# Performance work log

Measured on AMD Instinct MI355X. Metric: run time of the kernel, lower is better.

The kernel has to match this reference:

```python
"""Hybrid chunk-causal streaming-encoder trunk (interleaved token mixers).

Layer i uses token mixer (i mod 3): 0 = differential attention (NoPE, block-causal
chunk mask), 1 = S5 grouped complex-diagonal state space (ZOH, associative scan, GLU),
2 = multi-scale retention (chunkwise recurrent, rotary, per-head decay).
Every layer: x += mixer(rmsnorm(x)); x += sqrelu_mlp(rmsnorm(x)). Final rmsnorm.

Input  x: (BATCH, SEQ, D_MODEL) float32
Output  : (BATCH, SEQ, D_MODEL)
"""
import math
import jax, jax.numpy as jnp
from jax import lax

D_MODEL = 2048
BATCH = 4
SEQ = 4096
DEPTH = 4

CHUNK = 64
N_MIXERS = 3
EPS = 1e-6
DA_HEAD_DIM = 128
DA_HEADS = D_MODEL // (2 * DA_HEAD_DIM)
DA_VALUE_DIM = 2 * DA_HEAD_DIM
Q_BLOCK = 128
S5_GROUP = 16
S5_GROUPS = D_MODEL // S5_GROUP
S5_STATE = 64
S5_DT_MIN = 0.001
S5_DT_MAX = 0.1
RET_QK_DIM = 256
RET_HEADS = D_MODEL // RET_QK_DIM
RET_V_DIM = 2 * RET_QK_DIM
ROPE_BASE = 10000.0
D_FF = 4 * D_MODEL
N_A = (DEPTH + N_MIXERS - 1) // N_MIXERS
N_B = (DEPTH + N_MIXERS - 2) // N_MIXERS
N_C = DEPTH // N_MIXERS


F32 = jnp.float32


def rmsnorm(x, g):
    xf = x.astype(F32)
    y = xf * lax.rsqrt(jnp.mean(xf * xf, axis=-1, keepdims=True) + EPS)
    return (y * g.astype(F32)).astype(x.dtype)


def rotary(t, pos):
    half = t.shape[-1] // 2
    inv = 1.0 / (ROPE_BASE ** jnp.linspace(0.0, 1.0, half, dtype=F32))
    ang = pos[:, None] * inv[None, :]
    cos = jnp.cos(ang)[None, :, None, :]
    sin = jnp.sin(ang)[None, :, None, :]
    t1, t2 = t[..., :half], t[..., half:]
    return jnp.concatenate([t1 * cos - t2 * sin, t1 * sin + t2 * cos], axis=-1)


def diff_attention(h, w_in, lam_p, subln_g, w_out, lambda_init):
    B, S, D = h.shape
    q, k, v = jnp.split(h @ w_in, 3, axis=-1)
    q = q.reshape(B, S, DA_HEADS, 2, DA_HEAD_DIM).astype(F32) * DA_HEAD_DIM ** -0.5
    k = k.reshape(B, S, DA_HEADS, 2, DA_HEAD_DIM).astype(F32)
    v = v.reshape(B, S, DA_HEADS, DA_VALUE_DIM).astype(F32)
    lp = lam_p.astype(F32)
    lam = jnp.exp(jnp.sum(lp[0] * lp[1])) - jnp.exp(jnp.sum(lp[2] * lp[3])) + lambda_init
    n_blk = S // Q_BLOCK
    k_chunk = jnp.arange(S) // CHUNK
    q_blocks = q.reshape(B, n_blk, Q_BLOCK, DA_HEADS, 2, DA_HEAD_DIM).swapaxes(0, 1)

    def block(args):
        qb, bi = args
        q_chunk = (bi * Q_BLOCK + jnp.arange(Q_BLOCK)) // CHUNK
        mask = k_chunk[None, :] <= q_chunk[:, None]
        s = jnp.einsum('bqhtd,bkhtd->bhtqk', qb, k)
        p = jax.nn.softmax(jnp.where(mask, s, -jnp.inf), axis=-1)
        pd = p[:, :, 0] - lam * p[:, :, 1]
        return jnp.einsum('bhqk,bkhe->bqhe', pd, v)

    o = lax.map(block, (q_blocks, jnp.arange(n_blk)))
    o = o.swapaxes(0, 1).reshape(B, S, DA_HEADS, DA_VALUE_DIM)
    o = o * lax.rsqrt(jnp.mean(o * o, axis=-1, keepdims=True) + EPS)
    o = o * subln_g.astype(F32) * (1.0 - lambda_init)
    return o.reshape(B, S, D).astype(h.dtype) @ w_out


def _scan_combine(first, second):
    a1r, a1i, b1r, b1i = first
    a2r, a2i, b2r, b2i = second
    ar = a2r * a1r - a2i * a1i
    ai = a2r * a1i + a2i * a1r
    br = a2r * b1r - a2i * b1i + b2r
    bi = a2r * b1i + a2i * b1r + b2i
    return (ar, ai, br, bi)


def s5_mixer(h, a_re, a_im, log_dt, b_re, b_im, c_re, c_im, d_skip, w_glu):
    B, S, D = h.shape
    lam_re = a_re.astype(F32)
    lam_im = a_im.astype(F32)
    dt = jnp.exp(log_dt.astype(F32))[:, None]
    mag = jnp.exp(lam_re * dt)
    ab_re = mag * jnp.cos(lam_im * dt)
    ab_im = mag * jnp.sin(lam_im * dt)
    den = lam_re * lam_re + lam_im * lam_im
    nr, ni = ab_re - 1.0, ab_im
    coef_re = (nr * lam_re + ni * lam_im) / den
    coef_im = (ni * lam_re - nr * lam_im) / den
    br, bim = b_re.astype(F32), b_im.astype(F32)
    bb_re = coef_re[..., None] * br - coef_im[..., None] * bim
    bb_im = coef_re[..., None] * bim + coef_im[..., None] * br
    cr, ci = c_re.astype(F32), c_im.astype(F32)
    a_seq_re = jnp.broadcast_to(ab_re, (S, S5_GROUPS, S5_STATE))
    a_seq_im = jnp.broadcast_to(ab_im, (S, S5_GROUPS, S5_STATE))
    u = h.astype(F32).reshape(B, S, S5_GROUPS, S5_GROUP)

    def per_sequence(u_s):
        bu_re = jnp.einsum('sgc,gpc->sgp', u_s, bb_re)
        bu_im = jnp.einsum('sgc,gpc->sgp', u_s, bb_im)
        _, _, x_re, x_im = lax.associative_scan(
            _scan_combine, (a_seq_re, a_seq_im, bu_re, bu_im), axis=0)
        return jnp.einsum('sgp,gcp->sgc', x_re, cr) - jnp.einsum('sgp,gcp->sgc', x_im, ci)

    y = lax.map(per_sequence, u).reshape(B, S, D)
    y = y + d_skip.astype(F32) * h.astype(F32)
    g = jax.nn.gelu(y).astype(h.dtype)
    val, gate = jnp.split(g @ w_glu, 2, axis=-1)
    return val * jax.nn.sigmoid(gate)


def retention_mixer(h, w_in, w_out):
    B, S, D = h.shape
    proj = h @ w_in
    q, k, v, g = jnp.split(proj, [D, 2 * D, 4 * D], axis=-1)
    pos = jnp.arange(S, dtype=F32)
    q = rotary(q.reshape(B, S, RET_HEADS, RET_QK_DIM).astype(F32), pos)
    k = rotary(k.reshape(B, S, RET_HEADS, RET_QK_DIM).astype(F32), pos) * RET_QK_DIM ** -0.5
    v = v.reshape(B, S, RET_HEADS, RET_V_DIM).astype(F32)
    log_gamma = jnp.log(1.0 - jnp.exp2(-5.0 - jnp.arange(RET_HEADS, dtype=F32)))
    idx = jnp.arange(CHUNK, dtype=F32)
    intra_decay = jnp.exp(log_gamma[:, None, None] * jnp.abs(idx[:, None] - idx[None, :]))
    q_decay = jnp.exp(log_gamma[None, :] * (idx[:, None] + 1.0))
    k_decay = jnp.exp(log_gamma[None, :] * (CHUNK - 1.0 - idx[:, None]))
    chunk_decay = jnp.exp(log_gamma * CHUNK)
    n_ch = S // CHUNK

    def to_chunks(t):
        return t.reshape(B, n_ch, CHUNK, *t.shape[2:]).swapaxes(0, 1)

    def step(R, inp):
        qc, kc, vc = inp
        s = jnp.einsum('bnhd,bmhd->bhnm', qc, kc) * intra_decay
        o = jnp.einsum('bhnm,bmhe->bnhe', s, vc)
        o = o + jnp.einsum('bnhd,bhde->bnhe', qc * q_decay[..., None], R)
        R = R * chunk_decay[None, :, None, None] + jnp.einsum(
            'bmhd,bmhe->bhde', kc * k_decay[..., None], vc)
        return R, o

    R0 = jnp.zeros((B, RET_HEADS, RET_QK_DIM, RET_V_DIM), F32)
    _, o = lax.scan(step, R0, (to_chunks(q), to_chunks(k), to_chunks(v)))
    o = o.swapaxes(0, 1).reshape(B, S, RET_HEADS, RET_V_DIM)
    o = o * lax.rsqrt(jnp.mean(o * o, axis=-1, keepdims=True) + EPS)
    o = (jax.nn.silu(g.astype(F32)) * o.reshape(B, S, RET_HEADS * RET_V_DIM)).astype(h.dtype)
    return o @ w_out


def sqrelu_mlp(h, w1, w2):
    a = jax.nn.relu(h @ w1)
    return (a * a) @ w2


def setup_inputs(seed: int = 0) -> dict:
    key = jax.random.key(seed)
    ks = jax.random.split(key, 24)
    D = D_MODEL

    def w(k, shape, fan_in):
        return jax.random.normal(k, shape, F32) * fan_in ** -0.5

    def gain(k, shape):
        return 1.0 + 0.02 * jax.random.normal(k, shape, F32)

    G, P, C = S5_GROUPS, S5_STATE, S5_GROUP
    return {
        "x": jax.random.normal(ks[0], (BATCH, SEQ, D), F32),
        "norm_mix": gain(ks[1], (DEPTH, D)),
        "norm_mlp": gain(ks[2], (DEPTH, D)),
        "norm_final": gain(ks[3], (D,)),
        "a_w_in": w(ks[4], (N_A, D, 3 * D), D),
        "a_lambda": 0.1 * jax.random.normal(ks[5], (N_A, 4, DA_HEAD_DIM), F32),
        "a_subln": gain(ks[6], (N_A, DA_VALUE_DIM)),
        "a_w_out": w(ks[7], (N_A, D, D), D),
        "b_a_re": -0.5 + 0.01 * jax.random.normal(ks[8], (N_B, G, P), F32),
        "b_a_im": jnp.pi * jnp.arange(P, dtype=F32)[None, None, :]
                  + 0.01 * jax.random.normal(ks[9], (N_B, G, P), F32),
        "b_log_dt": jax.random.uniform(ks[10], (N_B, G), F32,
                                       math.log(S5_DT_MIN), math.log(S5_DT_MAX)),
        "b_b_re": w(ks[11], (N_B, G, P, C), 2 * C),
        "b_b_im": w(ks[12], (N_B, G, P, C), 2 * C),
        "b_c_re": w(ks[13], (N_B, G, C, P), 2 * P),
        "b_c_im": w(ks[14], (N_B, G, C, P), 2 * P),
        "b_d": jax.random.normal(ks[15], (N_B, D), F32),
        "b_w_glu": w(ks[16], (N_B, D, 2 * D), D),
        "c_w_in": w(ks[17], (N_C, D, 6 * D), D),
        "c_w_out": w(ks[18], (N_C, 2 * D, D), 2 * D),
        "mlp_w1": w(ks[19], (DEPTH, D, D_FF), D),
        "mlp_w2": w(ks[20], (DEPTH, D_FF, D), D_FF),
    }


def reference(x, norm_mix, norm_mlp, norm_final, a_w_in, a_lambda, a_subln, a_w_out,
              b_a_re, b_a_im, b_log_dt, b_b_re, b_b_im, b_c_re, b_c_im, b_d, b_w_glu,
              c_w_in, c_w_out, mlp_w1, mlp_w2):
    for i in range(DEPTH):
        kind = i % N_MIXERS
        j = i // N_MIXERS
        h = rmsnorm(x, norm_mix[i])
        if kind == 0:
            lambda_init = 0.8 - 0.6 * math.exp(-0.3 * i)
            mix = diff_attention(h, a_w_in[j], a_lambda[j], a_subln[j], a_w_out[j], lambda_init)
        elif kind == 1:
            mix = s5_mixer(h, b_a_re[j], b_a_im[j], b_log_dt[j], b_b_re[j], b_b_im[j],
                           b_c_re[j], b_c_im[j], b_d[j], b_w_glu[j])
        else:
            mix = retention_mixer(h, c_w_in[j], c_w_out[j])
        x = x + mix
        x = x + sqrelu_mlp(rmsnorm(x, norm_mlp[i]), mlp_w1[i], mlp_w2[i])
    return rmsnorm(x, norm_final)
```

## Files before the change

### kernel.hip

```cpp
#include <hip/hip_runtime.h>
#include <hip/hip_cooperative_groups.h>
#include <cstdio>
#include <cstdint>
namespace cg = cooperative_groups;

#define LAS __attribute__((address_space(3)))
typedef unsigned short bf16_t;
typedef short bf16x8 __attribute__((ext_vector_type(8)));
typedef short s16x4 __attribute__((ext_vector_type(4)));
typedef float f32x4 __attribute__((ext_vector_type(4)));
typedef float f32x2 __attribute__((ext_vector_type(2)));
typedef float f32x16 __attribute__((ext_vector_type(16)));
typedef unsigned u32x4 __attribute__((ext_vector_type(4)));
typedef unsigned u32x2 __attribute__((ext_vector_type(2)));

constexpr int T_ = 16384, D_ = 2048, S_ = 4096;
constexpr float EPS_ = 1e-6f;
constexpr int LDS_BYTES = 156672;

constexpr size_t SZ_A_IN = 6144ull * 2048 * 2, SZ_A_OUT = 2048ull * 2048 * 2, SZ_W1 = 8192ull * 2048 * 2;
constexpr size_t OFF_WT_A_IN = 0;
constexpr size_t OFF_WT_A_OUT = OFF_WT_A_IN + 2 * SZ_A_IN;
constexpr size_t OFF_WT_GLU = OFF_WT_A_OUT + 2 * SZ_A_OUT;
constexpr size_t OFF_WT_C_IN = OFF_WT_GLU + 4096ull * 2048 * 2;
constexpr size_t OFF_WT_C_OUT = OFF_WT_C_IN + 12288ull * 2048 * 2;
constexpr size_t OFF_WT_W1 = OFF_WT_C_OUT + 2048ull * 4096 * 2;
constexpr size_t OFF_WT_W2 = OFF_WT_W1 + 4 * SZ_W1;
constexpr size_t OFF_XB = OFF_WT_W2 + 4 * SZ_W1;
constexpr size_t OFF_BIG = OFF_XB + (size_t)T_ * D_ * 2;
constexpr size_t OFF_OA = OFF_BIG + (size_t)T_ * 12288 * 2;
constexpr size_t OFF_SS = OFF_OA + (size_t)T_ * 4096 * 2;
constexpr size_t OFF_RSSQ = OFF_SS + 9ull * T_ * 4;
constexpr size_t OFF_ROT = OFF_RSSQ + (size_t)T_ * 8 * 4;
constexpr size_t OFF_S5B = OFF_ROT + 4096ull * 128 * 8;
constexpr size_t OFF_S5C = OFF_S5B + 128ull * 128 * 16 * 2;
constexpr size_t OFF_S5AB = OFF_S5C + 128ull * 16 * 128 * 2;
constexpr size_t WS_END = OFF_S5AB + 128ull * 64 * 8;
constexpr size_t OFF_SSP = WS_END;
constexpr size_t OFF_RSQP = OFF_SSP + 9ull * 32 * T_ * 4;
constexpr size_t OFF_RSFIN = OFF_RSQP + 8ull * T_ * 8 * 4;
constexpr size_t OFF_BAR = OFF_RSFIN + (size_t)T_ * 4;
constexpr size_t WS_NEED = OFF_BAR + 256;
constexpr size_t OFF_ATT_SCR = OFF_BIG + (size_t)T_ * 6144 * 2;

struct Params {
    const float* x; const float* norm_mix; const float* norm_mlp; const float* norm_final;
    const float* a_w_in; const float* a_lambda; const float* a_subln; const float* a_w_out;
    const float* b_a_re; const float* b_a_im; const float* b_log_dt; const float* b_b_re; const float* b_b_im;
    const float* b_c_re; const float* b_c_im; const float* b_d; const float* b_w_glu;
    const float* c_w_in; const float* c_w_out; const float* mlp_w1; const float* mlp_w2;
    float* out; unsigned char* ws;
};

__device__ __forceinline__ unsigned cvt_pk_bf16(float lo, float hi) { unsigned r; asm volatile("v_cvt_pk_bf16_f32 %0, %1, %2" : "=v"(r) : "v"(lo), "v"(hi)); return r; }
__device__ __forceinline__ float bf2f(unsigned short b) { return __uint_as_float(((unsigned)b) << 16); }
__device__ __forceinline__ float bflo(unsigned w) { return __uint_as_float(w << 16); }
__device__ __forceinline__ float bfhi(unsigned w) { return __uint_as_float(w & 0xffff0000u); }
__device__ __forceinline__ unsigned short f2bf(float f) { return (unsigned short)(cvt_pk_bf16(f, 0.f) & 0xffffu); }

__device__ __forceinline__ int otid() { int t = threadIdx.x; asm volatile("" : "+v"(t)); return t; }
__device__ __forceinline__ int obid() { int t = blockIdx.x; asm volatile("" : "+s"(t)); return t; }

namespace pg8 {
constexpr int BM = 256, BK = 64, HALF = 128, HTB = HALF * BK * 2, STAGE_BYTES = 8 * HTB, NXCD = 8, WGM = 8;
__device__ __forceinline__ int lds_byte(int r, int c) { const int st = (r >> 4) * 2 + (c >> 5), rr = r & 15, cc = c & 31, ob = rr * 64 + cc * 2; return st * 1024 + (ob ^ (((ob >> 9) & 1) << 5)); }
__device__ __forceinline__ void stage_rc(int b, int& R, int& C) { const int st = b / 1024, sb = b % 1024, swz = sb ^ (((sb >> 9) & 1) << 5); R = (st >> 1) * 16 + swz / 64; C = (st & 1) * 32 + (swz % 64) / 2; }
struct Unit { int pm, pn; };
struct Gemm { const bf16_t* A; const bf16_t* Bt; int M, N, K; };
struct StaticOrder {
    int nM, nN, nwg, G, c;
    __device__ void init(int M, int N, int G_, int c_) { nM = M / BM; nN = N / BM; nwg = nM * nN; G = G_; c = c_; }
    __device__ bool next(int i, Unit& u) const {
        const long L = (long)i * G + c; if (L >= nwg) return false;
        int wgid = (int)L; { const int q = nwg / NXCD, r = nwg % NXCD, xcd = wgid % NXCD, off = wgid / NXCD; wgid = (xcd < r ? xcd * (q + 1) : r * (q + 1) + (xcd - r) * q) + off; }
        const int nig = WGM * nN, gid = wgid / nig, fm = gid * WGM, gsz = (nM - fm) < WGM ? (nM - fm) : WGM;
        u.pm = fm + ((wgid % nig) % gsz); u.pn = (wgid % nig) / gsz; return true;
    }
};

#define GAS __attribute__((address_space(1)))
struct EpiBf {
    bf16_t* O; int ldc; const float* ss; int mode; const f32x2* rot;
    __device__ __forceinline__ void operator()(const f32x4 (&acc)[2][2][4][2], const Unit& u, int wr, int wc, int fr, int fq) const {
        const int row0 = u.pm * BM + wr * 64 + fr, colt = u.pn * BM + wc * 32 + 4 * fq;
        int sub = 0;
        if (mode == 1) sub = 1;
        else if (mode == 2) { sub = u.pn < 8 ? 2 : (u.pn < 16 ? 3 : (u.pn < 32 ? 0 : 4)); }
        const GAS float* ssg = (const GAS float*)ss + (size_t)(fq * 8) * T_ + row0;
        float rs8[8];
#pragma unroll
        for (int r = 0; r < 8; ++r) { float a = 0.f;
#pragma unroll
            for (int sl = 0; sl < 8; ++sl) a += ssg[(size_t)sl * T_ + (r >> 2) * HALF + (r & 3) * 16];
            rs8[r] = a; }
#pragma unroll
        for (int r = 0; r < 8; ++r) { float a = rs8[r]; a += __shfl_xor(a, 16); a += __shfl_xor(a, 32); rs8[r] = rsqrtf(a * (1.0f / D_) + EPS_); }
        GAS bf16_t* Og = (GAS bf16_t*)O;
        if (sub == 2 || sub == 3) {
            const GAS f32x2* rotg = (const GAS f32x2*)rot + wc * 32 + 4 * fq;
#pragma unroll
            for (int ai = 0; ai < 2; ++ai) {
                f32x2 cs[4][2][4];
#pragma unroll
                for (int m = 0; m < 4; ++m) { const int row = row0 + ai * HALF + m * 16; const GAS f32x2* rp = rotg + (size_t)(row & (S_ - 1)) * 128;
#pragma unroll
                    for (int n = 0; n < 2; ++n)
#pragma unroll
                        for (int j = 0; j < 4; ++j) cs[m][n][j] = rp[n * 16 + j]; }
#pragma unroll
                for (int m = 0; m < 4; ++m) { const int row = row0 + ai * HALF + m * 16;
                    const float ksc = (sub == 3) ? 0.0625f * rs8[ai * 4 + m] : rs8[ai * 4 + m];
                    GAS bf16_t* rowp = Og + (size_t)row * ldc + colt;
#pragma unroll
                    for (int n = 0; n < 2; ++n) {
                        const f32x4 t1 = acc[ai][0][m][n] * ksc, t2 = acc[ai][1][m][n] * ksc;
                        f32x4 o1, o2;
#pragma unroll
                        for (int j = 0; j < 4; ++j) { const f32x2 c2 = cs[m][n][j]; o1[j] = t1[j] * c2.x - t2[j] * c2.y; o2[j] = t1[j] * c2.y + t2[j] * c2.x; }
                        u32x2 w1, w2; w1.x = cvt_pk_bf16(o1[0], o1[1]); w1.y = cvt_pk_bf16(o1[2], o1[3]); w2.x = cvt_pk_bf16(o2[0], o2[1]); w2.y = cvt_pk_bf16(o2[2], o2[3]);
                        *(GAS u32x2*)(rowp + n * 16) = w1; *(GAS u32x2*)(rowp + HALF + n * 16) = w2;
                    }
                }
            }
        } else {
#pragma unroll
            for (int ai = 0; ai < 2; ++ai)
#pragma unroll
                for (int m = 0; m < 4; ++m) {
                    const int row = row0 + ai * HALF + m * 16;
                    const float rs = rs8[ai * 4 + m];
                    GAS bf16_t* rowp = Og + (size_t)row * ldc + colt;
#pragma unroll
                    for (int bj = 0; bj < 2; ++bj)
#pragma unroll
                        for (int n = 0; n < 2; ++n) {
                            f32x4 v = acc[ai][bj][m][n] * rs;
                            if (sub == 1) {
#pragma unroll
                                for (int j = 0; j < 4; ++j) { const float r = fmaxf(v[j], 0.f); v[j] = r * r; }
                            } else if (sub == 4) {
#pragma unroll
                                for (int j = 0; j < 4; ++j) v[j] = v[j] / (1.0f + __expf(-v[j]));
                            }
                            u32x2 w; w.x = cvt_pk_bf16(v[0], v[1]); w.y = cvt_pk_bf16(v[2], v[3]);
                            *(GAS u32x2*)(rowp + bj * HALF + n * 16) = w;
                        }
                }
        }
    }
};
struct EpiRes {
    const float* xin; float* xout; bf16_t* xb; float* ssn; int glu;
    __device__ __forceinline__ void operator()(const f32x4 (&acc)[2][2][4][2], const Unit& u, int wr, int wc, int fr, int fq) const {
        const int row0 = u.pm * BM + wr * 64 + fr;
        const GAS float* xi = (const GAS float*)xin; GAS float* xo = (GAS float*)xout; GAS bf16_t* xbg = (GAS bf16_t*)xb; GAS float* ssg = (GAS float*)ssn;
        if (glu) {
            const size_t cb = (size_t)u.pn * HALF + wc * 32 + 4 * fq;
#pragma unroll
            for (int ai = 0; ai < 2; ++ai) {
                f32x4 xv[4][2];
#pragma unroll
                for (int m = 0; m < 4; ++m)
#pragma unroll
                    for (int n = 0; n < 2; ++n) xv[m][n] = *(const GAS f32x4*)(xi + (size_t)(row0 + ai * HALF + m * 16) * D_ + cb + n * 16);
#pragma unroll
                for (int m = 0; m < 4; ++m) {
                    const int row = row0 + ai * HALF + m * 16; const size_t off = (size_t)row * D_ + cb;
                    float sq = 0.f;
#pragma unroll
                    for (int n = 0; n < 2; ++n) {
                        const f32x4 va = acc[ai][0][m][n], ga = acc[ai][1][m][n];
                        f32x4 x4 = xv[m][n];
#pragma unroll
                        for (int j = 0; j < 4; ++j) { x4[j] += va[j] / (1.0f + __expf(-ga[j])); sq += x4[j] * x4[j]; }
                        *(GAS f32x4*)(xo + off + n * 16) = x4;
                        u32x2 w; w.x = cvt_pk_bf16(x4[0], x4[1]); w.y = cvt_pk_bf16(x4[2], x4[3]);
                        *(GAS u32x2*)(xbg + off + n * 16) = w;
                    }
                    sq += __shfl_xor(sq, 16); sq += __shfl_xor(sq, 32);
                    if (fq == 0) atomicAdd((float*)ssn + (size_t)((u.pn >> 1) * 4 + wc) * T_ + row, sq);
                }
            }
        } else {
            const size_t cb = (size_t)u.pn * BM + wc * 32 + 4 * fq;
#pragma unroll
            for (int ai = 0; ai < 2; ++ai) {
                f32x4 xv[4][2][2];
#pragma unroll
                for (int m = 0; m < 4; ++m)
#pragma unroll
                    for (int bj = 0; bj < 2; ++bj)
#pragma unroll
                        for (int n = 0; n < 2; ++n) xv[m][bj][n] = *(const GAS f32x4*)(xi + (size_t)(row0 + ai * HALF + m * 16) * D_ + cb + bj * HALF + n * 16);
#pragma unroll
                for (int m = 0; m < 4; ++m) {
                    const int row = row0 + ai * HALF + m * 16; const size_t off = (size_t)row * D_ + cb;
                    float sq = 0.f;
#pragma unroll
                    for (int bj = 0; bj < 2; ++bj)
#pragma unroll
                        for (int n = 0; n < 2; ++n) {
                            f32x4 x4 = xv[m][bj][n] + acc[ai][bj][m][n];
#pragma unroll
                            for (int j = 0; j < 4; ++j) sq += x4[j] * x4[j];
                            *(GAS f32x4*)(xo + off + bj * HALF + n * 16) = x4;
                            u32x2 w; w.x = cvt_pk_bf16(x4[0], x4[1]); w.y = cvt_pk_bf16(x4[2], x4[3]);
                            *(GAS u32x2*)(xbg + off + bj * HALF + n * 16) = w;
                        }
                    sq += __shfl_xor(sq, 16); sq += __shfl_xor(sq, 32);
                    if (fq == 0) ssg[(size_t)(u.pn * 4 + wc) * T_ + row] = sq;
                }
            }
        }
    }
};

template <class Epi, class Sched>
__device__ __forceinline__ void gemm_phase(LAS unsigned char* lds, const Gemm g, const Sched& S, const Epi& E) {
    const int tid = otid(), wid = __builtin_amdgcn_readfirstlane(tid >> 6), lane = tid & 63, wr = wid >> 2, wc = wid & 3, fr = lane & 15, fq = lane >> 4;
    const int K = g.K, nt = K / BK;
    unsigned voffA[2], voffB[2];
#pragma unroll
    for (int i = 0; i < 2; ++i) { int R, C; stage_rc(tid * 16 + i * 8192, R, C); voffA[i] = (unsigned)(R * K + C) * 2u; voffB[i] = voffA[i]; }
    const size_t kstep = (size_t)(BK * 2);
    const size_t hstep = (size_t)HALF * K * 2;
    const size_t tstep = 2 * hstep;
    const unsigned ldsw = (unsigned)wid * 1024u;
    const int aoff = lds_byte(wr * 64 + fr, fq * 8), boff = lds_byte(wc * 32 + fr, fq * 8);
#define PG8_SA(b, h) (((b) * 2 + (h)) * HTB)
#define PG8_SB(b, h) ((4 + (b) * 2 + (h)) * HTB)
#define PG8_STAGE(bufoff, gbase, voff) do { _Pragma("unroll") for (int _i = 0; _i < 2; ++_i) \
        __builtin_amdgcn_global_load_lds((const unsigned*)((const char*)(gbase) + (voff)[_i]), (LAS unsigned*)(lds + (bufoff) + ldsw + _i * 8192), 16, 0, 0); } while (0)
#define PG8_LDA(dst, b, h) do { _Pragma("unroll") for (int m = 0; m < 4; ++m) _Pragma("unroll") for (int k = 0; k < 2; ++k) dst[m][k] = *(const LAS bf16x8*)(lds + PG8_SA(b, h) + aoff + m * 2048 + k * 1024); } while (0)
#define PG8_LDB(dst, b, h) do { _Pragma("unroll") for (int n = 0; n < 2; ++n) _Pragma("unroll") for (int k = 0; k < 2; ++k) dst[n][k] = *(const LAS bf16x8*)(lds + PG8_SB(b, h) + boff + n * 2048 + k * 1024); } while (0)
#define PG8_MMA(ai, bj, At, Bt) do { __builtin_amdgcn_s_setprio(1); _Pragma("unroll") for (int m = 0; m < 4; ++m) _Pragma("unroll") for (int n = 0; n < 2; ++n) _Pragma("unroll") for (int k = 0; k < 2; ++k) \
        acc[ai][bj][m][n] = __builtin_amdgcn_mfma_f32_16x16x32_bf16(Bt[n][k], At[m][k], acc[ai][bj][m][n], 0, 0, 0); __builtin_amdgcn_s_setprio(0); } while (0)
#define PG8_WAIT_V(n) asm volatile("s_waitcnt vmcnt(" #n ")" ::: "memory")
#define PG8_WAIT_L(n) asm volatile("s_waitcnt lgkmcnt(" #n ")" ::: "memory")
#define PG8_BAR __builtin_amdgcn_s_barrier()
#define PG8_SCHED __builtin_amdgcn_sched_barrier(0)
    Unit cur, nxt; int ui = 0;
    if (!S.next(0, cur)) return;
    f32x4 acc[2][2][4][2];
#pragma unroll
    for (int a = 0; a < 2; ++a)
#pragma unroll
        for (int b = 0; b < 2; ++b)
#pragma unroll
            for (int m = 0; m < 4; ++m)
#pragma unroll
                for (int n = 0; n < 2; ++n) acc[a][b][m][n] = (f32x4){0.f, 0.f, 0.f, 0.f};
    bf16x8 At[4][2], B0[2][2], B1[2][2];
    const char* cA = (const char*)g.A + (size_t)cur.pm * tstep; const char* cB = (const char*)g.Bt + (size_t)cur.pn * tstep;
    PG8_STAGE(PG8_SB(0, 0), cB, voffB); PG8_STAGE(PG8_SA(0, 0), cA, voffA); PG8_STAGE(PG8_SB(0, 1), cB + hstep, voffB); PG8_STAGE(PG8_SA(0, 1), cA + hstep, voffA);
    if (wr == 1) PG8_BAR;
    PG8_WAIT_V(4); PG8_BAR;
    PG8_STAGE(PG8_SB(1, 0), cB + kstep, voffB); PG8_STAGE(PG8_SA(1, 0), cA + kstep, voffA); PG8_STAGE(PG8_SB(1, 1), cB + hstep + kstep, voffB);
    PG8_WAIT_V(6); PG8_BAR;
    for (;;) {
        const bool has_next = S.next(ui + 1, nxt);
        const char* nA = has_next ? (const char*)g.A + (size_t)nxt.pm * tstep : cA; const char* nB = has_next ? (const char*)g.Bt + (size_t)nxt.pn * tstep : cB;
        for (int t = 0; t < nt; t += 2) {
            const bool last = (t == nt - 2);
            const char* a1 = cA + (size_t)(t + 1) * kstep;
            const char* a2 = last ? nA : cA + (size_t)(t + 2) * kstep; const char* b2 = last ? nB : cB + (size_t)(t + 2) * kstep;
            const char* a3 = a2 + kstep; const char* b3 = b2 + kstep;
            PG8_LDB(B0, 0, 0); PG8_SCHED; PG8_LDA(At, 0, 0); PG8_STAGE(PG8_SA(1, 1), a1 + hstep, voffA);
            PG8_WAIT_L(8); PG8_BAR; PG8_WAIT_L(0); PG8_MMA(0, 0, At, B0); PG8_BAR; PG8_SCHED;
            PG8_LDB(B1, 0, 1); PG8_STAGE(PG8_SB(0, 0), b2, voffB);
            PG8_BAR; PG8_WAIT_L(0); PG8_MMA(0, 1, At, B1); PG8_BAR;
            PG8_LDA(At, 0, 1); PG8_STAGE(PG8_SA(0, 0), a2, voffA);
            PG8_BAR; PG8_WAIT_L(0); PG8_MMA(1, 0, At, B0); PG8_BAR; PG8_SCHED;
            PG8_STAGE(PG8_SB(0, 1), b2 + hstep, voffB);
            PG8_WAIT_V(6); PG8_BAR; PG8_MMA(1, 1, At, B1); PG8_BAR;
            PG8_LDB(B0, 1, 0); PG8_SCHED; PG8_LDA(At, 1, 0); PG8_STAGE(PG8_SA(0, 1), a2 + hstep, voffA);
            PG8_WAIT_L(8); PG8_BAR; PG8_WAIT_L(0); PG8_MMA(0, 0, At, B0); PG8_BAR; PG8_SCHED;
            PG8_LDB(B1, 1, 1); PG8_STAGE(PG8_SB(1, 0), b3, voffB);
            PG8_BAR; PG8_WAIT_L(0); PG8_MMA(0, 1, At, B1); PG8_BAR;
            PG8_LDA(At, 1, 1); PG8_STAGE(PG8_SA(1, 0), a3, voffA);
            PG8_BAR; PG8_WAIT_L(0); PG8_MMA(1, 0, At, B0); PG8_BAR; PG8_SCHED;
            PG8_STAGE(PG8_SB(1, 1), b3 + hstep, voffB);
            PG8_WAIT_V(6); PG8_BAR; PG8_MMA(1, 1, At, B1); PG8_BAR;
        }
        E(acc, cur, wr, wc, fr, fq);
        if (!has_next) break;
#pragma unroll
        for (int a = 0; a < 2; ++a)
#pragma unroll
            for (int b = 0; b < 2; ++b)
#pragma unroll
                for (int m = 0; m < 4; ++m)
// ... 87 lines not shown
    asm volatile("s_waitcnt lgkmcnt(0)" ::: "memory"); SBAR();
#define PK(L, H) (bf16x8){L[0], L[1], L[2], L[3], H[0], H[1], H[2], H[3]}
    od = __builtin_amdgcn_mfma_f32_32x32x16_bf16(pa0, PK(l0, h0), od, 0, 0, 0);
    od = __builtin_amdgcn_mfma_f32_32x32x16_bf16(pa1, PK(l1, h1), od, 0, 0, 0);
    od = __builtin_amdgcn_mfma_f32_32x32x16_bf16(pa2, PK(l2, h2), od, 0, 0, 0);
    od = __builtin_amdgcn_mfma_f32_32x32x16_bf16(pa3, PK(l3, h3), od, 0, 0, 0);
#undef PK
}
__device__ __forceinline__ void pv_d0(f32x16* o, int vb, bf16x8 pa0, bf16x8 pa1, bf16x8 pa2, bf16x8 pa3) {
    pv_one<0>(o[0], vb, pa0, pa1, pa2, pa3); pv_one<1>(o[1], vb, pa0, pa1, pa2, pa3); pv_one<2>(o[2], vb, pa0, pa1, pa2, pa3); pv_one<3>(o[3], vb, pa0, pa1, pa2, pa3);
}
__device__ __forceinline__ void attn_body(const bf16_t* __restrict__ Qb, const bf16_t* __restrict__ Kh, const bf16_t* __restrict__ Vh, int NT, int ntw, char* lds, f32x16 (&o)[4]) {
    const int tid = otid(), wid = __builtin_amdgcn_readfirstlane(tid >> 6), lane = tid & 63, r32 = lane & 31, hi = lane >> 5;
    char* V_lds = lds; char* K_lds = lds + 2 * SHM_V;
    float* wsf = (float*)(lds + 2 * SHM_V + 2 * SHM_K) + wid * 64; float* li_l = wsf; float* al_l = wsf + 32;
    float m_reg = -1e30f, l_reg = 0; bf16x8 qr[8];
#pragma unroll
    for (int d = 0; d < 4; ++d) o[d] = f32x16{};
    const bf16_t* Qw = Qb + (long)(wid * 32 + r32) * LDK + hi * 8;
#pragma unroll
    for (int d0 = 0; d0 < 8; ++d0) qr[d0] = *reinterpret_cast<const bf16x8*>(Qw + d0 * 16);
    const int sr = tid >> 4, sc = (tid & 15) * 8, vst0 = v_st(sr, sc), vst1 = v_st(32 + sr, sc);
    const int vb0 = (int)(uintptr_t)V_lds + v_rd_base(lane);
    struct { bf16x8 vs0, vs1, ks0, ks1; } sr_[2];
#define SLOAD(i, k0) do { sr_[i].vs0 = *reinterpret_cast<const bf16x8*>(&Vh[(long)((k0) + sr) * LDK + sc]); sr_[i].vs1 = *reinterpret_cast<const bf16x8*>(&Vh[(long)((k0) + 32 + sr) * LDK + sc]); \
    sr_[i].ks0 = *reinterpret_cast<const bf16x8*>(&Kh[(long)((k0) + sr) * LDK + sc]); sr_[i].ks1 = *reinterpret_cast<const bf16x8*>(&Kh[(long)((k0) + 32 + sr) * LDK + sc]); } while (0)
#define SWRITE(b, i) do { *(bf16x8*)(V_lds + (b) * SHM_V + vst0) = sr_[i].vs0;          \
    *(bf16x8*)(V_lds + (b) * SHM_V + vst1) = sr_[i].vs1; int kc = sc * 2;               \
    *(bf16x8*)(K_lds + (b) * SHM_K + KSWZ(sr, kc)) = sr_[i].ks0;                       \
    *(bf16x8*)(K_lds + (b) * SHM_K + KSWZ(32 + sr, kc)) = sr_[i].ks1; } while (0)
#define SWAIT() asm volatile("s_waitcnt vmcnt(4)" ::: "memory")
#define RESC(a) do { if (__any((a) < 1.f)) { if (hi == 0) al_l[r32] = (a); asm volatile("s_waitcnt lgkmcnt(0)" ::: "memory"); \
    _Pragma("unroll") for (int d = 0; d < 4; ++d) _Pragma("unroll") for (int r = 0; r < 16; ++r) o[d][r] *= al_l[crow(r, hi)]; } } while (0)
    f32x16 pA0, pA1, pB0, pB1; float mnA, mnB, alA, alB; bf16x8 pa0, pa1, pa2, pa3;
    constexpr int SE = 0, SO = 1;
    __syncthreads();
    SLOAD(SE, 0); asm volatile("s_waitcnt vmcnt(0)" ::: "memory"); SWRITE(0, SE); __syncthreads();
    qkt(pA0, pA1, K_lds, qr, r32, hi); partialSM(pA0, pA1, m_reg, mnA, alA, false);
    SLOAD(SO, KVBLK); if (2 < NT) SLOAD(SE, 2 * KVBLK);
    SWAIT(); SWRITE(1, SO); __syncthreads();
    for (int j = 1; j + 1 < NT; j += 2) {
        SBAR(); qkt(pB0, pB1, K_lds + SHM_K, qr, r32, hi);
        finishSM(pA0, pA1, alA, l_reg, pa0, pa1, pa2, pa3); SBAR();
        SLOAD(SO, (j + 2) * KVBLK); SBAR();
        pv_d0(o, vb0, pa0, pa1, pa2, pa3); partialSM(pB0, pB1, m_reg, mnB, alB, j >= ntw);
        __syncthreads(); SWAIT(); SWRITE(0, SE);
        RESC(alB); __syncthreads();
        SBAR(); qkt(pA0, pA1, K_lds, qr, r32, hi);
        finishSM(pB0, pB1, alB, l_reg, pa0, pa1, pa2, pa3); SBAR();
        if (j + 3 < NT) SLOAD(SE, (j + 3) * KVBLK); SBAR();
        pv_d0(o, vb0 + (int)SHM_V, pa0, pa1, pa2, pa3); partialSM(pA0, pA1, m_reg, mnA, alA, (j + 1) >= ntw);
        __syncthreads(); SWAIT(); SWRITE(1, SO);
        RESC(alA); __syncthreads();
    }
    SBAR(); qkt(pB0, pB1, K_lds + SHM_K, qr, r32, hi);
    finishSM(pA0, pA1, alA, l_reg, pa0, pa1, pa2, pa3); SBAR();
    pv_d0(o, vb0, pa0, pa1, pa2, pa3); partialSM(pB0, pB1, m_reg, mnB, alB, (NT - 1) >= ntw);
    __syncthreads(); RESC(alB);
    finishSM(pB0, pB1, alB, l_reg, pa0, pa1, pa2, pa3); SBAR();
    pv_d0(o, vb0 + (int)SHM_V, pa0, pa1, pa2, pa3);
    if (hi == 0) li_l[r32] = l_reg; asm volatile("s_waitcnt lgkmcnt(0)" ::: "memory");
#pragma unroll
    for (int r = 0; r < 16; ++r) { const float rl = __builtin_amdgcn_rcpf(li_l[crow(r, hi)]);
#pragma unroll
        for (int d = 0; d < 4; ++d) o[d][r] *= rl; }
#undef SLOAD
#undef SWRITE
#undef SWAIT
#undef RESC
}
}

__device__ __forceinline__ void sincos_red(double ang, float& s, float& c) {
    const double k = rint(ang * 0.15915494309189535);
    const float r = (float)(ang - k * 6.283185307179586);
    s = __sinf(r); c = __cosf(r);
}
__device__ __forceinline__ float gelu_tanh(float y) {
    const float z = 0.7978845608028654f * (y + 0.044715f * y * y * y);
    const float th = 1.0f - 2.0f / (1.0f + __expf(2.0f * z));
    return 0.5f * y * (1.0f + th);
}

__device__ __forceinline__ void conv_tile(const float* __restrict__ W, bf16_t* __restrict__ Wt, int K, int N, const float* __restrict__ gain, int glu, int tile, unsigned* ldsw) {
    const int tid = otid();
    const int ntn = N >> 7; const int tk = tile / ntn, tn = tile - tk * ntn; const int k0 = tk << 7, n0 = tn << 7;
    const int kp = tid >> 5, nl = (tid & 31) << 2;
    f32x4 va[4], vb[4];
#pragma unroll
    for (int i = 0; i < 4; ++i) { const int k = 2 * (kp + 16 * i);
        va[i] = *(const f32x4*)(W + (size_t)(k0 + k) * N + n0 + nl); vb[i] = *(const f32x4*)(W + (size_t)(k0 + k + 1) * N + n0 + nl); }
    __syncthreads();
#pragma unroll
    for (int i = 0; i < 4; ++i) { const int kpair = kp + 16 * i; const int k = 2 * kpair;
        const float ga = gain ? gain[k0 + k] : 1.f, gb = gain ? gain[k0 + k + 1] : 1.f;
#pragma unroll
        for (int j = 0; j < 4; ++j) ldsw[(nl + j) * 65 + kpair] = cvt_pk_bf16(va[i][j] * ga, vb[i][j] * gb); }
    __syncthreads();
    int nbase = n0;
    if (glu) { const int bj = n0 >> 11, pn = (n0 & 2047) >> 7; nbase = 256 * pn + 128 * bj; }
#pragma unroll
    for (int i = 0; i < 4; ++i) { const int n = (tid >> 4) + 32 * i, k8 = tid & 15;
        u32x4 w; w.x = ldsw[n * 65 + k8 * 4 + 0]; w.y = ldsw[n * 65 + k8 * 4 + 1]; w.z = ldsw[n * 65 + k8 * 4 + 2]; w.w = ldsw[n * 65 + k8 * 4 + 3];
        *(u32x4*)(Wt + (size_t)(nbase + n) * K + k0 + k8 * 8) = w; }
}

__device__ __forceinline__ void prep_phase(const Params& p, unsigned char* shm) {
    const int tid = otid(), bid = obid(), G = gridDim.x;
    unsigned char* ws = p.ws;
    for (int t = bid; t < 12800; t += G) {
        const float* W; bf16_t* Wt; int K, N, glu = 0; const float* gain = nullptr; int tile;
        if (t < 1536) { const int j = t / 768; tile = t - j * 768; W = p.a_w_in + (size_t)j * 2048 * 6144; Wt = (bf16_t*)(ws + OFF_WT_A_IN + j * SZ_A_IN); K = 2048; N = 6144; gain = p.norm_mix + (size_t)(3 * j) * D_; }
        else if (t < 2048) { const int u = t - 1536; const int j = u / 256; tile = u - j * 256; W = p.a_w_out + (size_t)j * 2048 * 2048; Wt = (bf16_t*)(ws + OFF_WT_A_OUT + j * SZ_A_OUT); K = 2048; N = 2048; }
        else if (t < 2560) { tile = t - 2048; W = p.b_w_glu; Wt = (bf16_t*)(ws + OFF_WT_GLU); K = 2048; N = 4096; glu = 1; }
        else if (t < 4096) { tile = t - 2560; W = p.c_w_in; Wt = (bf16_t*)(ws + OFF_WT_C_IN); K = 2048; N = 12288; gain = p.norm_mix + 2 * D_; }
        else if (t < 4608) { tile = t - 4096; W = p.c_w_out; Wt = (bf16_t*)(ws + OFF_WT_C_OUT); K = 4096; N = 2048; }
        else if (t < 8704) { const int u = t - 4608; const int i = u / 1024; tile = u - i * 1024; W = p.mlp_w1 + (size_t)i * 2048 * 8192; Wt = (bf16_t*)(ws + OFF_WT_W1 + i * SZ_W1); K = 2048; N = 8192; gain = p.norm_mlp + (size_t)i * D_; }
        else { const int u = t - 8704; const int i = u / 1024; tile = u - i * 1024; W = p.mlp_w2 + (size_t)i * 8192 * 2048; Wt = (bf16_t*)(ws + OFF_WT_W2 + i * SZ_W1); K = 8192; N = 2048; }
        conv_tile(W, Wt, K, N, gain, glu, tile, (unsigned*)shm);
    }
    {
        float* ss = (float*)(ws + OFF_SSP); bf16_t* xb = (bf16_t*)(ws + OFF_XB);
        const int wid = tid >> 6, lane = tid & 63;
        for (int row = bid * 8 + wid; row < T_; row += G * 8) {
            const float* xr = p.x + (size_t)row * D_; float sq = 0.f;
#pragma unroll
            for (int i = 0; i < 8; ++i) { const f32x4 v = *(const f32x4*)(xr + (i * 64 + lane) * 4);
                sq += v[0] * v[0] + v[1] * v[1] + v[2] * v[2] + v[3] * v[3];
                u32x2 w; w.x = cvt_pk_bf16(v[0], v[1]); w.y = cvt_pk_bf16(v[2], v[3]);
                *(u32x2*)(xb + (size_t)row * D_ + (i * 64 + lane) * 4) = w; }
#pragma unroll
            for (int o = 32; o > 0; o >>= 1) sq += __shfl_xor(sq, o);
            if (lane < 32) ss[(size_t)lane * T_ + row] = (lane == 0) ? sq : 0.f;
        }
        for (int i = bid * 512 + tid; i < 32 * T_; i += G * 512) ss[(size_t)3 * 32 * T_ + i] = 0.f;
        float* rssq = (float*)(ws + OFF_RSQP);
        for (int i = bid * 512 + tid; i < 64 * T_; i += G * 512) rssq[i] = 0.f;
    }
    {
        f32x2* rot = (f32x2*)(ws + OFF_ROT);
        for (int i = bid * 512 + tid; i < 4096 * 128; i += G * 512) {
            const int pos = i >> 7, j = i & 127;
            const double inv = exp(-9.210340371976184 * ((double)j / 127.0));
            float s, c; sincos_red((double)pos * inv, s, c);
            f32x2 v; v.x = c; v.y = s; rot[i] = v;
        }
    }
    {
        bf16_t* Bm = (bf16_t*)(ws + OFF_S5B); bf16_t* Cm = (bf16_t*)(ws + OFF_S5C); f32x2* AB = (f32x2*)(ws + OFF_S5AB);
        const float* gmix = p.norm_mix + 1 * D_;
        for (int i = bid * 512 + tid; i < 128 * 64; i += G * 512) {
            const int g = i >> 6, pp = i & 63;
            const float lre = p.b_a_re[i], lim = p.b_a_im[i];
            const float dt = __expf(p.b_log_dt[g]);
            const float mag = __expf(lre * dt);
            float sn, cs; sincos_red((double)lim * (double)dt, sn, cs);
            const float abr = mag * cs, abi = mag * sn;
            const float den = lre * lre + lim * lim;
            const float nr = abr - 1.0f, ni = abi;
            const float cr_ = (nr * lre + ni * lim) / den, ci_ = (ni * lre - nr * lim) / den;
            f32x2 ab; ab.x = abr; ab.y = abi; AB[i] = ab;
#pragma unroll
            for (int c = 0; c < 16; ++c) {
                const float br = p.b_b_re[(size_t)i * 16 + c], bi = p.b_b_im[(size_t)i * 16 + c];
                const float gm = gmix[g * 16 + c];
                Bm[((size_t)g * 128 + pp) * 16 + c] = f2bf((cr_ * br - ci_ * bi) * gm);
                Bm[((size_t)g * 128 + 64 + pp) * 16 + c] = f2bf((cr_ * bi + ci_ * br) * gm);
                Cm[((size_t)g * 16 + c) * 128 + pp] = f2bf(p.b_c_re[((size_t)g * 16 + c) * 64 + pp]);
                Cm[((size_t)g * 16 + c) * 128 + 64 + pp] = f2bf(-p.b_c_im[((size_t)g * 16 + c) * 64 + pp]);
            }
        }
    }
}

__device__ __forceinline__ void attn_phase(const Params& p, int j, float lambda_init, unsigned char* shm) {
    const int tid = otid(), wid = __builtin_amdgcn_readfirstlane(tid >> 6), lane = tid & 63, r32 = lane & 31, hi = lane >> 5;
    const bf16_t* qkv = (const bf16_t*)(p.ws + OFF_BIG);
    bf16_t* oa = (bf16_t*)(p.ws + OFF_OA);
    float* scr = (float*)(p.ws + OFF_ATT_SCR) + (size_t)obid() * 2 * 32768;
    float lam;
    { const float* lp = p.a_lambda + (size_t)j * 512;
      float a = lp[lane] * lp[128 + lane] + lp[64 + lane] * lp[192 + lane];
      float b = lp[256 + lane] * lp[384 + lane] + lp[320 + lane] * lp[448 + lane];
#pragma unroll
      for (int o = 32; o > 0; o >>= 1) { a += __shfl_xor(a, o); b += __shfl_xor(b, o); }
      lam = __expf(a) - __expf(b) + lambda_init; lam = __uint_as_float(__builtin_amdgcn_readfirstlane(__float_as_uint(lam))); }
    const float* sub = p.a_subln + (size_t)j * 256;
    const int c = obid(); const int xcd = c & 7, jj = c >> 3;
    const int bh = xcd * 4 + (jj >> 3), pi = jj & 7;
    const int b = bh >> 3, h = bh & 7;
#pragma unroll 1
    for (int it = 0; it < 2; ++it) {
        const int qb = it == 0 ? (15 - pi) : pi;
        const int NT = 4 * qb + 4, ntw = 4 * qb + (wid >> 1) + 1;
        const size_t tok0 = (size_t)b * S_ + (size_t)qb * 256;
        f32x16 o[4];
#pragma unroll 1
        for (int ps = 0; ps < 4; ++ps) {
            const int e = ps >> 1, t = ps & 1;
            float* sc = scr + e * 32768;
            att::attn_body(qkv + tok0 * 6144 + h * 256 + t * 128, qkv + (size_t)b * S_ * 6144 + 2048 + h * 256 + t * 128,
                           qkv + (size_t)b * S_ * 6144 + 4096 + h * 256 + e * 128, NT, ntw, (char*)shm, o);
// ... 392 lines not shown
```

Measured before the change: 10.33 ms.

## Permute weight columns for 16-byte epilogue stores and prefetch conversion tiles

The weight-conversion pass now permutes output columns within each 32-column group. Each lane then owns 8 contiguous output columns in the GEMM epilogues, so the bf16 and f32 epilogue writes become single 16-byte stores instead of split 8-byte ones. The prep phase also becomes software-pipelined: the next tile's fp32 weights and gains are loaded into registers while the current tile is transposed and stored. This relies on the column permutation, epilogue indexing and rotary table lookup all staying consistent, and the prefetch raises register pressure.

```diff
diff --git a/kernel.hip b/kernel.hip
--- a/kernel.hip
+++ b/kernel.hip
@@ -82,7 +82,7 @@
 struct EpiBf {
     bf16_t* O; int ldc; const float* ss; int mode; const f32x2* rot;
     __device__ __forceinline__ void operator()(const f32x4 (&acc)[2][2][4][2], const Unit& u, int wr, int wc, int fr, int fq) const {
-        const int row0 = u.pm * BM + wr * 64 + fr, colt = u.pn * BM + wc * 32 + 4 * fq;
+        const int row0 = u.pm * BM + wr * 64 + fr, colt = u.pn * BM + wc * 32 + 8 * fq;
         int sub = 0;
         if (mode == 1) sub = 1;
         else if (mode == 2) { sub = u.pn < 8 ? 2 : (u.pn < 16 ? 3 : (u.pn < 32 ? 0 : 4)); }
@@ -97,7 +97,7 @@
         for (int r = 0; r < 8; ++r) { float a = rs8[r]; a += __shfl_xor(a, 16); a += __shfl_xor(a, 32); rs8[r] = rsqrtf(a * (1.0f / D_) + EPS_); }
         GAS bf16_t* Og = (GAS bf16_t*)O;
         if (sub == 2 || sub == 3) {
-            const GAS f32x2* rotg = (const GAS f32x2*)rot + wc * 32 + 4 * fq;
+            const GAS f32x2* rotg = (const GAS f32x2*)rot + wc * 32 + 8 * fq;
 #pragma unroll
             for (int ai = 0; ai < 2; ++ai) {
                 f32x2 cs[4][2][4];
@@ -106,20 +106,21 @@
 #pragma unroll
                     for (int n = 0; n < 2; ++n)
 #pragma unroll
-                        for (int j = 0; j < 4; ++j) cs[m][n][j] = rp[n * 16 + j]; }
+                        for (int j = 0; j < 4; ++j) cs[m][n][j] = rp[n * 4 + j]; }
 #pragma unroll
                 for (int m = 0; m < 4; ++m) { const int row = row0 + ai * HALF + m * 16;
                     const float ksc = (sub == 3) ? 0.0625f * rs8[ai * 4 + m] : rs8[ai * 4 + m];
                     GAS bf16_t* rowp = Og + (size_t)row * ldc + colt;
+                    u32x4 w1, w2;
 #pragma unroll
                     for (int n = 0; n < 2; ++n) {
                         const f32x4 t1 = acc[ai][0][m][n] * ksc, t2 = acc[ai][1][m][n] * ksc;
                         f32x4 o1, o2;
 #pragma unroll
                         for (int j = 0; j < 4; ++j) { const f32x2 c2 = cs[m][n][j]; o1[j] = t1[j] * c2.x - t2[j] * c2.y; o2[j] = t1[j] * c2.y + t2[j] * c2.x; }
-                        u32x2 w1, w2; w1.x = cvt_pk_bf16(o1[0], o1[1]); w1.y = cvt_pk_bf16(o1[2], o1[3]); w2.x = cvt_pk_bf16(o2[0], o2[1]); w2.y = cvt_pk_bf16(o2[2], o2[3]);
-                        *(GAS u32x2*)(rowp + n * 16) = w1; *(GAS u32x2*)(rowp + HALF + n * 16) = w2;
+                        w1[2 * n] = cvt_pk_bf16(o1[0], o1[1]); w1[2 * n + 1] = cvt_pk_bf16(o1[2], o1[3]); w2[2 * n] = cvt_pk_bf16(o2[0], o2[1]); w2[2 * n + 1] = cvt_pk_bf16(o2[2], o2[3]);
                     }
+                    *(GAS u32x4*)(rowp) = w1; *(GAS u32x4*)(rowp + HALF) = w2;
                 }
             }
         } else {
@@ -131,7 +132,8 @@
                     const float rs = rs8[ai * 4 + m];
                     GAS bf16_t* rowp = Og + (size_t)row * ldc + colt;
 #pragma unroll
-                    for (int bj = 0; bj < 2; ++bj)
+                    for (int bj = 0; bj < 2; ++bj) {
+                        u32x4 w;
 #pragma unroll
                         for (int n = 0; n < 2; ++n) {
                             f32x4 v = acc[ai][bj][m][n] * rs;
@@ -142,9 +144,10 @@
 #pragma unroll
                                 for (int j = 0; j < 4; ++j) v[j] = v[j] / (1.0f + __expf(-v[j]));
                             }
-                            u32x2 w; w.x = cvt_pk_bf16(v[0], v[1]); w.y = cvt_pk_bf16(v[2], v[3]);
-                            *(GAS u32x2*)(rowp + bj * HALF + n * 16) = w;
+                            w[2 * n] = cvt_pk_bf16(v[0], v[1]); w[2 * n + 1] = cvt_pk_bf16(v[2], v[3]);
                         }
+                        *(GAS u32x4*)(rowp + bj * HALF) = w;
+                    }
                 }
         }
     }
@@ -155,58 +158,60 @@
         const int row0 = u.pm * BM + wr * 64 + fr;
         const GAS float* xi = (const GAS float*)xin; GAS float* xo = (GAS float*)xout; GAS bf16_t* xbg = (GAS bf16_t*)xb; GAS float* ssg = (GAS float*)ssn;
         if (glu) {
-            const size_t cb = (size_t)u.pn * HALF + wc * 32 + 4 * fq;
+            const size_t cb = (size_t)u.pn * HALF + wc * 32 + 8 * fq;
 #pragma unroll
             for (int ai = 0; ai < 2; ++ai) {
                 f32x4 xv[4][2];
 #pragma unroll
                 for (int m = 0; m < 4; ++m)
 #pragma unroll
-                    for (int n = 0; n < 2; ++n) xv[m][n] = *(const GAS f32x4*)(xi + (size_t)(row0 + ai * HALF + m * 16) * D_ + cb + n * 16);
+                    for (int n = 0; n < 2; ++n) xv[m][n] = *(const GAS f32x4*)(xi + (size_t)(row0 + ai * HALF + m * 16) * D_ + cb + n * 4);
+#pragma unroll
+                for (int m = 0; m < 4; ++m) {
+                    const int row = row0 + ai * HALF + m * 16; const size_t off = (size_t)row * D_ + cb;
+                    float sq = 0.f; u32x4 w;
+#pragma unroll
+                    for (int n = 0; n < 2; ++n) {
+                        const f32x4 va = acc[ai][0][m][n], ga = acc[ai][1][m][n];
+                        f32x4 x4 = xv[m][n];
+#pragma unroll
+                        for (int j = 0; j < 4; ++j) { x4[j] += va[j] / (1.0f + __expf(-ga[j])); sq += x4[j] * x4[j]; }
+                        *(GAS f32x4*)(xo + off + n * 4) = x4;
+                        w[2 * n] = cvt_pk_bf16(x4[0], x4[1]); w[2 * n + 1] = cvt_pk_bf16(x4[2], x4[3]);
+                    }
+                    *(GAS u32x4*)(xbg + off) = w;
+                    sq += __shfl_xor(sq, 16); sq += __shfl_xor(sq, 32);
+                    if (fq == 0) atomicAdd((float*)ssn + (size_t)((u.pn >> 1) * 4 + wc) * T_ + row, sq);
+                }
+            }
+        } else {
+            const size_t cb = (size_t)u.pn * BM + wc * 32 + 8 * fq;
+#pragma unroll
+            for (int ai = 0; ai < 2; ++ai) {
+                f32x4 xv[4][2][2];
+#pragma unroll
+                for (int m = 0; m < 4; ++m)
+#pragma unroll
+                    for (int bj = 0; bj < 2; ++bj)
+#pragma unroll
+                        for (int n = 0; n < 2; ++n) xv[m][bj][n] = *(const GAS f32x4*)(xi + (size_t)(row0 + ai * HALF + m * 16) * D_ + cb + bj * HALF + n * 4);
 #pragma unroll
                 for (int m = 0; m < 4; ++m) {
                     const int row = row0 + ai * HALF + m * 16; const size_t off = (size_t)row * D_ + cb;
                     float sq = 0.f;
 #pragma unroll
-                    for (int n = 0; n < 2; ++n) {
-                        const f32x4 va = acc[ai][0][m][n], ga = acc[ai][1][m][n];
-                        f32x4 x4 = xv[m][n];
-#pragma unroll
-                        for (int j = 0; j < 4; ++j) { x4[j] += va[j] / (1.0f + __expf(-ga[j])); sq += x4[j] * x4[j]; }
-                        *(GAS f32x4*)(xo + off + n * 16) = x4;
-                        u32x2 w; w.x = cvt_pk_bf16(x4[0], x4[1]); w.y = cvt_pk_bf16(x4[2], x4[3]);
-                        *(GAS u32x2*)(xbg + off + n * 16) = w;
-                    }
-                    sq += __shfl_xor(sq, 16); sq += __shfl_xor(sq, 32);
-                    if (fq == 0) atomicAdd((float*)ssn + (size_t)((u.pn >> 1) * 4 + wc) * T_ + row, sq);
-                }
-            }
-        } else {
-            const size_t cb = (size_t)u.pn * BM + wc * 32 + 4 * fq;
-#pragma unroll
-            for (int ai = 0; ai < 2; ++ai) {
-                f32x4 xv[4][2][2];
-#pragma unroll
-                for (int m = 0; m < 4; ++m)
-#pragma unroll
-                    for (int bj = 0; bj < 2; ++bj)
-#pragma unroll
-                        for (int n = 0; n < 2; ++n) xv[m][bj][n] = *(const GAS f32x4*)(xi + (size_t)(row0 + ai * HALF + m * 16) * D_ + cb + bj * HALF + n * 16);
-#pragma unroll
-                for (int m = 0; m < 4; ++m) {
-                    const int row = row0 + ai * HALF + m * 16; const size_t off = (size_t)row * D_ + cb;
-                    float sq = 0.f;
-#pragma unroll
-                    for (int bj = 0; bj < 2; ++bj)
+                    for (int bj = 0; bj < 2; ++bj) {
+                        u32x4 w;
 #pragma unroll
                         for (int n = 0; n < 2; ++n) {
                             f32x4 x4 = xv[m][bj][n] + acc[ai][bj][m][n];
 #pragma unroll
                             for (int j = 0; j < 4; ++j) sq += x4[j] * x4[j];
-                            *(GAS f32x4*)(xo + off + bj * HALF + n * 16) = x4;
-                            u32x2 w; w.x = cvt_pk_bf16(x4[0], x4[1]); w.y = cvt_pk_bf16(x4[2], x4[3]);
-                            *(GAS u32x2*)(xbg + off + bj * HALF + n * 16) = w;
+                            *(GAS f32x4*)(xo + off + bj * HALF + n * 4) = x4;
+                            w[2 * n] = cvt_pk_bf16(x4[0], x4[1]); w[2 * n + 1] = cvt_pk_bf16(x4[2], x4[3]);
                         }
+                        *(GAS u32x4*)(xbg + off + bj * HALF) = w;
+                    }
                     sq += __shfl_xor(sq, 16); sq += __shfl_xor(sq, 32);
                     if (fq == 0) ssg[(size_t)(u.pn * 4 + wc) * T_ + row] = sq;
                 }
@@ -460,42 +465,57 @@
     return 0.5f * y * (1.0f + th);
 }
 
-__device__ __forceinline__ void conv_tile(const float* __restrict__ W, bf16_t* __restrict__ Wt, int K, int N, const float* __restrict__ gain, int glu, int tile, unsigned* ldsw) {
-    const int tid = otid();
-    const int ntn = N >> 7; const int tk = tile / ntn, tn = tile - tk * ntn; const int k0 = tk << 7, n0 = tn << 7;
+struct ConvJob { const float* W; bf16_t* Wt; const float* gain; int K, N, glu, tile; };
+struct ConvRegs { f32x4 va[4], vb[4]; float ga[4], gb[4]; };
+__device__ __forceinline__ ConvJob conv_decode(const Params& p, unsigned char* ws, int t) {
+    ConvJob j; j.glu = 0; j.gain = nullptr;
+    if (t < 1536) { const int q = t / 768; j.tile = t - q * 768; j.W = p.a_w_in + (size_t)q * 2048 * 6144; j.Wt = (bf16_t*)(ws + OFF_WT_A_IN + q * SZ_A_IN); j.K = 2048; j.N = 6144; j.gain = p.norm_mix + (size_t)(3 * q) * D_; }
+    else if (t < 2048) { const int u = t - 1536; const int q = u / 256; j.tile = u - q * 256; j.W = p.a_w_out + (size_t)q * 2048 * 2048; j.Wt = (bf16_t*)(ws + OFF_WT_A_OUT + q * SZ_A_OUT); j.K = 2048; j.N = 2048; }
+    else if (t < 2560) { j.tile = t - 2048; j.W = p.b_w_glu; j.Wt = (bf16_t*)(ws + OFF_WT_GLU); j.K = 2048; j.N = 4096; j.glu = 1; }
+    else if (t < 4096) { j.tile = t - 2560; j.W = p.c_w_in; j.Wt = (bf16_t*)(ws + OFF_WT_C_IN); j.K = 2048; j.N = 12288; j.gain = p.norm_mix + 2 * D_; }
+    else if (t < 4608) { j.tile = t - 4096; j.W = p.c_w_out; j.Wt = (bf16_t*)(ws + OFF_WT_C_OUT); j.K = 4096; j.N = 2048; }
+    else if (t < 8704) { const int u = t - 4608; const int i = u / 1024; j.tile = u - i * 1024; j.W = p.mlp_w1 + (size_t)i * 2048 * 8192; j.Wt = (bf16_t*)(ws + OFF_WT_W1 + i * SZ_W1); j.K = 2048; j.N = 8192; j.gain = p.norm_mlp + (size_t)i * D_; }
+    else { const int u = t - 8704; const int i = u / 1024; j.tile = u - i * 1024; j.W = p.mlp_w2 + (size_t)i * 8192 * 2048; j.Wt = (bf16_t*)(ws + OFF_WT_W2 + i * SZ_W1); j.K = 8192; j.N = 2048; }
+    return j;
+}
+__device__ __forceinline__ void conv_load(const ConvJob& j, ConvRegs& r, int tid) {
+    const int ntn = j.N >> 7; const int tk = j.tile / ntn, tn = j.tile - tk * ntn; const int k0 = tk << 7, n0 = tn << 7;
     const int kp = tid >> 5, nl = (tid & 31) << 2;
-    f32x4 va[4], vb[4];
 #pragma unroll
     for (int i = 0; i < 4; ++i) { const int k = 2 * (kp + 16 * i);
-        va[i] = *(const f32x4*)(W + (size_t)(k0 + k) * N + n0 + nl); vb[i] = *(const f32x4*)(W + (size_t)(k0 + k + 1) * N + n0 + nl); }
+        r.va[i] = *(const f32x4*)(j.W + (size_t)(k0 + k) * j.N + n0 + nl); r.vb[i] = *(const f32x4*)(j.W + (size_t)(k0 + k + 1) * j.N + n0 + nl);
+        r.ga[i] = j.gain ? j.gain[k0 + k] : 1.f; r.gb[i] = j.gain ? j.gain[k0 + k + 1] : 1.f; }
+}
+__device__ __forceinline__ void conv_store(const ConvJob& j, const ConvRegs& r, int tid, unsigned* ldsw) {
+    const int ntn = j.N >> 7; const int tk = j.tile / ntn, tn = j.tile - tk * ntn; const int k0 = tk << 7, n0 = tn << 7;
+    const int kp = tid >> 5, nl = (tid & 31) << 2;
     __syncthreads();
 #pragma unroll
-    for (int i = 0; i < 4; ++i) { const int kpair = kp + 16 * i; const int k = 2 * kpair;
-        const float ga = gain ? gain[k0 + k] : 1.f, gb = gain ? gain[k0 + k + 1] : 1.f;
-#pragma unroll
-        for (int j = 0; j < 4; ++j) ldsw[(nl + j) * 65 + kpair] = cvt_pk_bf16(va[i][j] * ga, vb[i][j] * gb); }
+    for (int i = 0; i < 4; ++i) { const int kpair = kp + 16 * i;
+#pragma unroll
+        for (int jj = 0; jj < 4; ++jj) ldsw[(nl + jj) * 65 + kpair] = cvt_pk_bf16(r.va[i][jj] * r.ga[i], r.vb[i][jj] * r.gb[i]); }
     __syncthreads();
     int nbase = n0;
-    if (glu) { const int bj = n0 >> 11, pn = (n0 & 2047) >> 7; nbase = 256 * pn + 128 * bj; }
+    if (j.glu) { const int bj = n0 >> 11, pn = (n0 & 2047) >> 7; nbase = 256 * pn + 128 * bj; }
 #pragma unroll
     for (int i = 0; i < 4; ++i) { const int n = (tid >> 4) + 32 * i, k8 = tid & 15;
         u32x4 w; w.x = ldsw[n * 65 + k8 * 4 + 0]; w.y = ldsw[n * 65 + k8 * 4 + 1]; w.z = ldsw[n * 65 + k8 * 4 + 2]; w.w = ldsw[n * 65 + k8 * 4 + 3];
-        *(u32x4*)(Wt + (size_t)(nbase + n) * K + k0 + k8 * 8) = w; }
+        const int c5 = n & 31, np = (n & ~31) | (16 * ((c5 >> 2) & 1) + 4 * (c5 >> 3) + (c5 & 3));
+        *(u32x4*)(j.Wt + (size_t)(nbase + np) * j.K + k0 + k8 * 8) = w; }
 }
 
 __device__ __forceinline__ void prep_phase(const Params& p, unsigned char* shm) {
     const int tid = otid(), bid = obid(), G = gridDim.x;
     unsigned char* ws = p.ws;
-    for (int t = bid; t < 12800; t += G) {
-        const float* W; bf16_t* Wt; int K, N, glu = 0; const float* gain = nullptr; int tile;
-        if (t < 1536) { const int j = t / 768; tile = t - j * 768; W = p.a_w_in + (size_t)j * 2048 * 6144; Wt = (bf16_t*)(ws + OFF_WT_A_IN + j * SZ_A_IN); K = 2048; N = 6144; gain = p.norm_mix + (size_t)(3 * j) * D_; }
-        else if (t < 2048) { const int u = t - 1536; const int j = u / 256; tile = u - j * 256; W = p.a_w_out + (size_t)j * 2048 * 2048; Wt = (bf16_t*)(ws + OFF_WT_A_OUT + j * SZ_A_OUT); K = 2048; N = 2048; }
-        else if (t < 2560) { tile = t - 2048; W = p.b_w_glu; Wt = (bf16_t*)(ws + OFF_WT_GLU); K = 2048; N = 4096; glu = 1; }
-        else if (t < 4096) { tile = t - 2560; W = p.c_w_in; Wt = (bf16_t*)(ws + OFF_WT_C_IN); K = 2048; N = 12288; gain = p.norm_mix + 2 * D_; }
-        else if (t < 4608) { tile = t - 4096; W = p.c_w_out; Wt = (bf16_t*)(ws + OFF_WT_C_OUT); K = 4096; N = 2048; }
-        else if (t < 8704) { const int u = t - 4608; const int i = u / 1024; tile = u - i * 1024; W = p.mlp_w1 + (size_t)i * 2048 * 8192; Wt = (bf16_t*)(ws + OFF_WT_W1 + i * SZ_W1); K = 2048; N = 8192; gain = p.norm_mlp + (size_t)i * D_; }
-        else { const int u = t - 8704; const int i = u / 1024; tile = u - i * 1024; W = p.mlp_w2 + (size_t)i * 8192 * 2048; Wt = (bf16_t*)(ws + OFF_WT_W2 + i * SZ_W1); K = 8192; N = 2048; }
-        conv_tile(W, Wt, K, N, gain, glu, tile, (unsigned*)shm);
+    {
+        ConvJob jc = conv_decode(p, ws, bid); ConvRegs rc; conv_load(jc, rc, tid);
+#pragma unroll 1
+        for (int t = bid; t < 12800; t += G) {
+            ConvJob jn = jc; ConvRegs rn = rc;
+            if (t + G < 12800) { jn = conv_decode(p, ws, t + G); conv_load(jn, rn, tid); }
+            conv_store(jc, rc, tid, (unsigned*)shm);
+            jc = jn; rc = rn;
+        }
     }
     {
         float* ss = (float*)(ws + OFF_SSP); bf16_t* xb = (bf16_t*)(ws + OFF_XB);
```

After: 10.18 ms. About the same (-1.4%).
